# Kernel tuning notes

Hardware: AMD Instinct MI355X
Metric: run time of the kernel (lower is better)

## Reference

```python
import math
import jax, jax.numpy as jnp
from jax import lax

D_MODEL = 1024
BATCH = 4
SEQ = 4096
DEPTH = 2

D_MIX = D_MODEL
RET_WIDTH = D_MIX // 4
SSM_WIDTH = D_MIX // 4
ATT_WIDTH = D_MIX // 2
RET_DK = 64
RET_DV = 64
RET_HEADS = RET_WIDTH // RET_DV
RET_CHUNK = 128
SSM_CPG = 16
SSM_GROUPS = SSM_WIDTH // SSM_CPG
SSM_STATE = 64
ATT_HEAD_DIM = 64
ATT_HEADS = ATT_WIDTH // ATT_HEAD_DIM
ATT_KV_HEADS = 2
ATT_GQ = ATT_HEADS // ATT_KV_HEADS
KV_WIDTH = ATT_KV_HEADS * ATT_HEAD_DIM
ATT_WINDOW = 128
ATT_BLOCK = 128
D_IN = 4 * RET_WIDTH + SSM_WIDTH + ATT_WIDTH + 2 * KV_WIDTH
N_EXPERTS = 16
EXPERT_FF = 2 * D_MODEL
EC_FACTOR = 2
DEEPNORM_ALPHA = (2.0 * DEPTH) ** 0.25
DEEPNORM_BETA = (8.0 * DEPTH) ** -0.25
LN_EPS = 1e-5
NEG_INF = -1e30


def _split_points():
    sizes = (RET_WIDTH, RET_WIDTH, RET_WIDTH, RET_WIDTH, SSM_WIDTH, ATT_WIDTH, KV_WIDTH, KV_WIDTH)
    points, acc = [], 0
    for s in sizes[:-1]:
        acc += s
        points.append(acc)
    return points


def layer_norm(x, g, b):
    xf = x.astype(jnp.float32)
    mu = jnp.mean(xf, axis=-1, keepdims=True)
    var = jnp.mean(jnp.square(xf - mu), axis=-1, keepdims=True)
    y = (xf - mu) * lax.rsqrt(var + LN_EPS) * g.astype(jnp.float32) + b.astype(jnp.float32)
    return y.astype(x.dtype)


def retention(q, k, v, g, theta):
    f32 = jnp.float32
    bsz, seq, _ = q.shape
    nc = seq // RET_CHUNK
    log_gamma = jax.nn.log_sigmoid(theta.astype(f32))
    lg_f, lg_b = log_gamma[0], log_gamma[1]
    shp = (bsz, nc, RET_CHUNK, RET_HEADS, RET_DK)
    qc = q.astype(f32).reshape(shp)
    kc = k.astype(f32).reshape(shp) * RET_DK ** -0.5
    vc = v.astype(f32).reshape(bsz, nc, RET_CHUNK, RET_HEADS, RET_DV)
    pos = jnp.arange(RET_CHUNK, dtype=f32)
    dist = pos[:, None] - pos[None, :]
    adist = jnp.abs(dist)
    dmat = jnp.where(dist >= 0, jnp.exp(lg_f[:, None, None] * adist),
                     jnp.exp(lg_b[:, None, None] * adist))
    scores = jnp.einsum('bcihd,bcjhd->bchij', qc, kc) * dmat
    inner = jnp.einsum('bchij,bcjhe->bcihe', scores, vc)
    w_f = jnp.exp(lg_f[None, :] * (RET_CHUNK - 1 - pos)[:, None])
    w_b = jnp.exp(lg_b[None, :] * pos[:, None])
    kv_f = jnp.einsum('bcjhd,bcjhe->cbhde', kc * w_f[:, :, None], vc)
    kv_b = jnp.einsum('bcjhd,bcjhe->cbhde', kc * w_b[:, :, None], vc)
    dec_f = jnp.exp(lg_f * RET_CHUNK)[None, :, None, None]
    dec_b = jnp.exp(lg_b * RET_CHUNK)[None, :, None, None]
    zero = jnp.zeros((bsz, RET_HEADS, RET_DK, RET_DV), f32)
    _, state_f = lax.scan(lambda s, kv: (dec_f * s + kv, s), zero, kv_f)
    _, state_b = lax.scan(lambda s, kv: (dec_b * s + kv, s), zero, kv_b, reverse=True)
    q_f = qc * jnp.exp(lg_f[None, :] * (pos + 1.0)[:, None])[:, :, None]
    q_b = qc * jnp.exp(lg_b[None, :] * (RET_CHUNK - pos)[:, None])[:, :, None]
    out = (inner + jnp.einsum('bcihd,cbhde->bcihe', q_f, state_f)
           + jnp.einsum('bcihd,cbhde->bcihe', q_b, state_b))
    mu = jnp.mean(out, axis=-1, keepdims=True)
    var = jnp.mean(jnp.square(out - mu), axis=-1, keepdims=True)
    out = ((out - mu) * lax.rsqrt(var + LN_EPS)).reshape(bsz, seq, RET_WIDTH)
    return (jax.nn.silu(g.astype(f32)) * out).astype(q.dtype)


def _ssm_combine(e1, e2):
    a1, b1 = e1
    a2, b2 = e2
    return a2 * a1, a2 * b1 + b2


def s5_mixer(u, lam_re, lam_im, log_step, b_re, b_im, c_re, c_im, d, w_glu, b_glu):
    f32 = jnp.float32
    bsz, seq, _ = u.shape
    lam = lax.complex(lam_re.astype(f32), lam_im.astype(f32))
    step = jnp.exp(log_step.astype(f32))[..., None]
    lam_bar = jnp.exp(lam * step)
    b = lax.complex(b_re.astype(f32), b_im.astype(f32))
    b_bar = ((lam_bar - 1.0) / lam)[..., None] * b[None]
    uf = u.astype(f32)
    ug = uf.reshape(bsz, seq, SSM_GROUPS, SSM_CPG).astype(jnp.complex64)
    bu = jnp.einsum('blgc,rgpc->rblgp', ug, b_bar)
    bu = jnp.stack([bu[0], bu[1][:, ::-1]])
    a = jnp.broadcast_to(lam_bar[:, None, None], bu.shape)
    _, states = lax.associative_scan(_ssm_combine, (a, bu), axis=2)
    states = jnp.stack([states[0], states[1][:, ::-1]])
    c = lax.complex(c_re.astype(f32), c_im.astype(f32))
    y = jnp.einsum('rgcp,rblgp->blgc', c, states).real.reshape(bsz, seq, SSM_WIDTH)
    y = jax.nn.gelu(y + d.astype(f32) * uf)
    gate = jax.nn.sigmoid(y @ w_glu.astype(f32) + b_glu.astype(f32))
    return (y * gate).astype(u.dtype)


def window_sink_attention(q, k, v, sink):
    f32 = jnp.float32
    bsz, seq, _ = q.shape
    nc = seq // ATT_BLOCK
    qb = q.reshape(bsz, nc, ATT_BLOCK, ATT_KV_HEADS, ATT_GQ, ATT_HEAD_DIM) * ATT_HEAD_DIM ** -0.5
    pad = ((0, 0), (1, 1), (0, 0), (0, 0), (0, 0))
    kp = jnp.pad(k.reshape(bsz, nc, ATT_BLOCK, ATT_KV_HEADS, ATT_HEAD_DIM), pad)
    vp = jnp.pad(v.reshape(bsz, nc, ATT_BLOCK, ATT_KV_HEADS, ATT_HEAD_DIM), pad)
    kb = jnp.concatenate([kp[:, :-2], kp[:, 1:-1], kp[:, 2:]], axis=2)
    vb = jnp.concatenate([vp[:, :-2], vp[:, 1:-1], vp[:, 2:]], axis=2)
    scores = jnp.einsum('bcqkgd,bcskd->bckgqs', qb, kb).astype(f32)
    span = jnp.arange(3 * ATT_BLOCK)
    rel = span[None, :] - ATT_BLOCK - jnp.arange(ATT_BLOCK)[:, None]
    spos = jnp.arange(nc)[:, None] * ATT_BLOCK - ATT_BLOCK + span[None, :]
    valid = (jnp.abs(rel) <= ATT_WINDOW)[None] & ((spos >= 0) & (spos < seq))[:, None, :]
    slopes = jnp.exp2(-8.0 * jnp.arange(1, ATT_HEADS + 1, dtype=f32) / ATT_HEADS)
    slopes = slopes.reshape(ATT_KV_HEADS, ATT_GQ)[None, None, :, :, None, None]
    scores = scores - slopes * jnp.abs(rel).astype(f32)
    scores = jnp.where(valid[None, :, None, None], scores, NEG_INF)
    sink_f = sink.astype(f32).reshape(ATT_KV_HEADS, ATT_GQ)[None, None, :, :, None, None]
    m = jnp.maximum(jnp.max(scores, axis=-1, keepdims=True), sink_f)
    p = jnp.exp(scores - m)
    denom = jnp.sum(p, axis=-1, keepdims=True) + jnp.exp(sink_f - m)
    probs = (p / denom).astype(v.dtype)
    out = jnp.einsum('bckgqs,bcskd->bcqkgd', probs, vb)
    return out.reshape(bsz, seq, ATT_WIDTH)


def expert_choice_ffn(x, router_w, w_gate, w_up, w_down):
    bsz, seq, _ = x.shape
    cap = EC_FACTOR * seq // N_EXPERTS
    logits = jnp.einsum('bld,de->ble', x, router_w).astype(jnp.float32)
    aff = jax.nn.softmax(logits, axis=-1)
    gates, idx = lax.top_k(jnp.swapaxes(aff, 1, 2), cap)
    bidx = jnp.arange(bsz)[:, None, None]
    xs = x[bidx, idx]
    hdn = jax.nn.silu(jnp.einsum('becd,edf->becf', xs, w_gate)) * jnp.einsum('becd,edf->becf', xs, w_up)
    out = jnp.einsum('becf,efd->becd', hdn, w_down) * gates[..., None]
    return jnp.zeros_like(x).at[bidx, idx].add(out.astype(x.dtype))


def setup_inputs(seed: int = 0) -> dict:
    key = jax.random.key(seed)
    ks = jax.random.split(key, 26)
    f32 = jnp.float32

    def nrm(k, shape, scale):
        return scale * jax.random.normal(k, shape, f32)

    x = nrm(ks[0], (BATCH, SEQ, D_MODEL), 1.0)
    ln_in_g = 1.0 + nrm(ks[1], (D_MODEL,), 0.02)
    ln_in_b = nrm(ks[2], (D_MODEL,), 0.02)
    col_scale = jnp.concatenate([
        jnp.ones((2 * RET_WIDTH,), f32), jnp.full((RET_WIDTH,), DEEPNORM_BETA, f32),
        jnp.ones((RET_WIDTH + SSM_WIDTH + ATT_WIDTH + KV_WIDTH,), f32),
        jnp.full((KV_WIDTH,), DEEPNORM_BETA, f32)])
    w_in = nrm(ks[3], (DEPTH, D_MODEL, D_IN), D_MODEL ** -0.5) * col_scale
    p_decay = 1.0 - jnp.exp2(-5.0 - jnp.arange(RET_HEADS, dtype=f32))
    ret_theta = jnp.log(p_decay / (1.0 - p_decay))[None, None, :] + nrm(ks[4], (DEPTH, 2, RET_HEADS), 0.05)
    ssm_lambda_re = -0.5 + nrm(ks[5], (DEPTH, 2, SSM_GROUPS, SSM_STATE), 0.01)
    ssm_lambda_im = jnp.pi * jnp.arange(SSM_STATE, dtype=f32) + nrm(ks[6], (DEPTH, 2, SSM_GROUPS, SSM_STATE), 0.01)
    ssm_log_step = jax.random.uniform(ks[7], (DEPTH, 2, SSM_GROUPS), f32, math.log(1e-3), math.log(1e-1))
    ssm_b_re = nrm(ks[8], (DEPTH, SSM_GROUPS, SSM_STATE, SSM_CPG), (2.0 * SSM_CPG) ** -0.5)
    ssm_b_im = nrm(ks[9], (DEPTH, SSM_GROUPS, SSM_STATE, SSM_CPG), (2.0 * SSM_CPG) ** -0.5)
    ssm_c_re = nrm(ks[10], (DEPTH, 2, SSM_GROUPS, SSM_CPG, SSM_STATE), (4.0 * SSM_STATE) ** -0.5)
    ssm_c_im = nrm(ks[11], (DEPTH, 2, SSM_GROUPS, SSM_CPG, SSM_STATE), (4.0 * SSM_STATE) ** -0.5)
    ssm_d = nrm(ks[12], (DEPTH, SSM_WIDTH), 1.0)
    ssm_w_glu = nrm(ks[13], (DEPTH, SSM_WIDTH, SSM_WIDTH), SSM_WIDTH ** -0.5)
    ssm_b_glu = nrm(ks[14], (DEPTH, SSM_WIDTH), 0.02)
    attn_sink = nrm(ks[15], (DEPTH, ATT_HEADS), 1.0)
    w_out = nrm(ks[16], (DEPTH, D_MIX, D_MODEL), D_MIX ** -0.5 * DEEPNORM_BETA)
    ln1_g = 1.0 + nrm(ks[17], (DEPTH, D_MODEL), 0.02)
    ln1_b = nrm(ks[18], (DEPTH, D_MODEL), 0.02)
    router_w = nrm(ks[19], (DEPTH, D_MODEL, N_EXPERTS), D_MODEL ** -0.5)
    exp_w_gate = nrm(ks[20], (DEPTH, N_EXPERTS, D_MODEL, EXPERT_FF), D_MODEL ** -0.5)
    exp_w_up = nrm(ks[21], (DEPTH, N_EXPERTS, D_MODEL, EXPERT_FF), D_MODEL ** -0.5 * DEEPNORM_BETA)
    exp_w_down = nrm(ks[22], (DEPTH, N_EXPERTS, EXPERT_FF, D_MODEL), EXPERT_FF ** -0.5 * DEEPNORM_BETA)
    ln2_g = 1.0 + nrm(ks[23], (DEPTH, D_MODEL), 0.02)
    ln2_b = nrm(ks[24], (DEPTH, D_MODEL), 0.02)
    return {"x": x, "ln_in_g": ln_in_g, "ln_in_b": ln_in_b, "w_in": w_in, "ret_theta": ret_theta,
            "ssm_lambda_re": ssm_lambda_re, "ssm_lambda_im": ssm_lambda_im, "ssm_log_step": ssm_log_step,
            "ssm_b_re": ssm_b_re, "ssm_b_im": ssm_b_im, "ssm_c_re": ssm_c_re, "ssm_c_im": ssm_c_im,
            "ssm_d": ssm_d, "ssm_w_glu": ssm_w_glu, "ssm_b_glu": ssm_b_glu, "attn_sink": attn_sink,
            "w_out": w_out, "ln1_g": ln1_g, "ln1_b": ln1_b, "router_w": router_w,
            "exp_w_gate": exp_w_gate, "exp_w_up": exp_w_up, "exp_w_down": exp_w_down,
            "ln2_g": ln2_g, "ln2_b": ln2_b}


def reference(x, ln_in_g, ln_in_b, w_in, ret_theta, ssm_lambda_re, ssm_lambda_im, ssm_log_step,
              ssm_b_re, ssm_b_im, ssm_c_re, ssm_c_im, ssm_d, ssm_w_glu, ssm_b_glu, attn_sink,
              w_out, ln1_g, ln1_b, router_w, exp_w_gate, exp_w_up, exp_w_down, ln2_g, ln2_b):
# ... rest of the reference not shown
```

## Files before the change

### kernel.hip

```cpp
#include <hip/hip_runtime.h>
#include <hip/hip_cooperative_groups.h>
#include <cstdio>
#include <cstdint>
namespace cg = cooperative_groups;
namespace pg8 {
#define PG8_LAS __attribute__((address_space(3)))
typedef unsigned short bf16_t;
typedef short bf16x8 __attribute__((ext_vector_type(8)));
typedef float f32x4 __attribute__((ext_vector_type(4)));
typedef unsigned u32x4 __attribute__((ext_vector_type(4)));
constexpr int BM = 256, BK = 64, HALF = 128, HTB = HALF * BK * 2  , STAGE_BYTES = 8 * HTB, NXCD = 8, WGM = 8;

__host__ __device__ __forceinline__ int lds_byte(int r, int c) { const int st = (r >> 4) * 2 + (c >> 5), rr = r & 15, cc = c & 31, ob = rr * 64 + cc * 2; return st * 1024 + (ob ^ (((ob >> 9) & 1) << 5)); }
__host__ __device__ __forceinline__ void stage_rc(int b, int& R, int& C) { const int st = b / 1024, sb = b % 1024, swz = sb ^ (((sb >> 9) & 1) << 5); R = (st >> 1) * 16 + swz / 64; C = (st & 1) * 32 + (swz % 64) / 2; }
__host__ __device__ __forceinline__ int perm32(int rho) { const int n = rho >> 4, i = rho & 15; return 8 * (i >> 2) + 4 * n + (i & 3); }

struct Unit { int pm, pn; };
struct Gemm { const bf16_t* A; const bf16_t* Bt; int M, N, K; };

struct StaticOrder {
    int nM, nN, nwg, G, c;
    __host__ __device__ void init(int M, int N, int G_, int c_) { nM = M / BM; nN = N / BM; nwg = nM * nN; G = G_; c = c_; }
    __host__ __device__ bool next(int i, Unit& u) const {
        const long L = (long)i * G + c; if (L >= nwg) return false;
// ... 36 lines not shown
                    *(u32x4*)(rowp + bj * HALF) = w; } }
    }
};
struct EpiResF32 {
    static constexpr bool PERM = false, AFTER_DRAIN = false;
    const bf16_t* base; float* O; int ldc; float alpha;
    __device__ __forceinline__ void operator()(const f32x4 (&acc)[2][2][4][2], const Unit& u, int wr, int wc, int fr, int fq) const {
        const int row0 = u.pm * BM + wr * 64 + fr, col0 = u.pn * BM + wc * 32 + 4 * fq;
#pragma unroll
        for (int ai = 0; ai < 2; ++ai)
#pragma unroll
            for (int m = 0; m < 4; ++m) { const size_t ro = (size_t)(row0 + ai * HALF + m * 16) * ldc + col0;
#pragma unroll
                for (int bj = 0; bj < 2; ++bj)
#pragma unroll
                    for (int n = 0; n < 2; ++n) { const u32x2 bw = *(const u32x2*)(base + ro + bj * HALF + 16 * n);
                        f32x4 b; b[0] = __uint_as_float(bw.x << 16); b[1] = __uint_as_float(bw.x & 0xffff0000u); b[2] = __uint_as_float(bw.y << 16); b[3] = __uint_as_float(bw.y & 0xffff0000u);
                        *(f32x4*)(O + ro + bj * HALF + 16 * n) = b * alpha + acc[ai][bj][m][n]; } }
    }
};
struct EpiSwiGLU {
    static constexpr bool PERM = true, AFTER_DRAIN = false;
    bf16_t* O; int ldc; int ntn;
    __device__ __forceinline__ void operator()(const f32x4 (&acc)[2][2][4][2], const Unit& u, int wr, int wc, int fr, int fq) const {
        const int row0 = u.pm * BM + wr * 64 + fr, col0 = ((u.pn % ntn) * BM + wc * 32 + 8 * fq) >> 1;
#pragma unroll
        for (int ai = 0; ai < 2; ++ai)
#pragma unroll
            for (int m = 0; m < 4; ++m) { bf16_t* rowp = O + (size_t)(row0 + ai * HALF + m * 16) * ldc + col0;
#pragma unroll
                for (int bj = 0; bj < 2; ++bj) { const f32x4 v0 = acc[ai][bj][m][0], v1 = acc[ai][bj][m][1];
                    const float h0 = v0[0] * v0[1] * __builtin_amdgcn_rcpf(1.f + __expf(-v0[0])), h1 = v0[2] * v0[3] * __builtin_amdgcn_rcpf(1.f + __expf(-v0[2]));
                    const float h2 = v1[0] * v1[1] * __builtin_amdgcn_rcpf(1.f + __expf(-v1[0])), h3 = v1[2] * v1[3] * __builtin_amdgcn_rcpf(1.f + __expf(-v1[2]));
                    u32x2 w; w.x = cvt_pk_bf16(h0, h1); w.y = cvt_pk_bf16(h2, h3);
                    *(u32x2*)(rowp + bj * (HALF / 2)) = w; } }
    }
};
struct EpiScaleRow {
    static constexpr bool PERM = true, AFTER_DRAIN = false;
    bf16_t* O; int ldc; int ntn; const float* gate;
    __device__ __forceinline__ void operator()(const f32x4 (&acc)[2][2][4][2], const Unit& u, int wr, int wc, int fr, int fq) const {
        const int row0 = u.pm * BM + wr * 64 + fr, col0 = (u.pn % ntn) * BM + wc * 32 + 8 * fq;
#pragma unroll
        for (int ai = 0; ai < 2; ++ai)
#pragma unroll
            for (int m = 0; m < 4; ++m) { const int row = row0 + ai * HALF + m * 16; const float gsc = gate[row]; bf16_t* rowp = O + (size_t)row * ldc + col0;
#pragma unroll
                for (int bj = 0; bj < 2; ++bj) { const f32x4 v0 = acc[ai][bj][m][0] * gsc, v1 = acc[ai][bj][m][1] * gsc;
                    u32x4 w; w.x = cvt_pk_bf16(v0[0], v0[1]); w.y = cvt_pk_bf16(v0[2], v0[3]); w.z = cvt_pk_bf16(v1[0], v1[1]); w.w = cvt_pk_bf16(v1[2], v1[3]);
                    *(u32x4*)(rowp + bj * HALF) = w; } }
    }
};

template <class Epi, class Sched, bool ALIGN_EPI = false, bool SP2 = false>
__device__ __forceinline__ void gemm_phase(PG8_LAS unsigned char* lds, const Gemm g, const Sched& S, const Epi& E) {
    int tid_ = threadIdx.x; asm volatile("" : "+v"(tid_)); const int tid = tid_, wid = __builtin_amdgcn_readfirstlane(tid >> 6), lane = tid & 63, wr = wid >> 2, wc = wid & 3, fr = lane & 15, fq = lane >> 4;
    const int K = g.K, nt = K / BK;
    unsigned voffA[2], voffB[2];
#pragma unroll
    for (int i = 0; i < 2; ++i) { int R, C; stage_rc(tid * 16 + i * 8192, R, C); const int Rb = Epi::PERM ? ((R & ~31) + perm32(R & 31)) : R;
        voffA[i] = (unsigned)(R * K + C) * 2u; voffB[i] = (unsigned)(Rb * K + C) * 2u; }
    const size_t kstep = (size_t)(BK * 2);
    const size_t hstep = (size_t)HALF * K * 2;
    const size_t tstep = 2 * hstep;
    const unsigned ldsw = (unsigned)wid * 1024u;
    const int aoff = lds_byte(wr * 64 + fr, fq * 8), boff = lds_byte(wc * 32 + fr, fq * 8);
#define PG8_SA(b, h) (((b) * 2 + (h)) * HTB)
#define PG8_SB(b, h) ((4 + (b) * 2 + (h)) * HTB)
#define PG8_STAGE(bufoff, gbase, voff) do { _Pragma("unroll") for (int _i = 0; _i < 2; ++_i) \
        __builtin_amdgcn_global_load_lds((const unsigned*)((const char*)(gbase) + (voff)[_i]), (PG8_LAS unsigned*)(lds + (bufoff) + ldsw + _i * 8192), 16, 0, 0); } while (0)
#define PG8_LDA(dst, b, h) do { _Pragma("unroll") for (int m = 0; m < 4; ++m) _Pragma("unroll") for (int k = 0; k < 2; ++k) dst[m][k] = *(const PG8_LAS bf16x8*)(lds + PG8_SA(b, h) + aoff + m * 2048 + k * 1024); } while (0)
#define PG8_LDB(dst, b, h) do { _Pragma("unroll") for (int n = 0; n < 2; ++n) _Pragma("unroll") for (int k = 0; k < 2; ++k) dst[n][k] = *(const PG8_LAS bf16x8*)(lds + PG8_SB(b, h) + boff + n * 2048 + k * 1024); } while (0)
#define PG8_MMA(ai, bj, At, Bt) do { __builtin_amdgcn_s_setprio(1); _Pragma("unroll") for (int m = 0; m < 4; ++m) _Pragma("unroll") for (int n = 0; n < 2; ++n) _Pragma("unroll") for (int k = 0; k < 2; ++k) \
        acc[ai][bj][m][n] = __builtin_amdgcn_mfma_f32_16x16x32_bf16(Bt[n][k], At[m][k], acc[ai][bj][m][n], 0, 0, 0); __builtin_amdgcn_s_setprio(0); } while (0)
#define PG8_WAIT_V(n) asm volatile("s_waitcnt vmcnt(" #n ")" ::: "memory")
#define PG8_WAIT_L(n) asm volatile("s_waitcnt lgkmcnt(" #n ")" ::: "memory")
#define PG8_BAR __builtin_amdgcn_s_barrier()
#define PG8_SCHED __builtin_amdgcn_sched_barrier(0)
    Unit cur, nxt; int ui = 0;
    if (!S.next(0, cur)) return;
    f32x4 acc[2][2][4][2];
#pragma unroll
    for (int a = 0; a < 2; ++a)
#pragma unroll
        for (int b = 0; b < 2; ++b)
#pragma unroll
            for (int m = 0; m < 4; ++m)
#pragma unroll
                for (int n = 0; n < 2; ++n) acc[a][b][m][n] = (f32x4){0.f, 0.f, 0.f, 0.f};
    bf16x8 At[4][2], B0[2][2], B1[2][2];
    const char* cA = (const char*)g.A + (size_t)cur.pm * tstep; const char* cB = (const char*)g.Bt + (size_t)cur.pn * tstep;
    S.a_ready(cur);
    if constexpr (SP2) {
        PG8_STAGE(PG8_SB(0, 0), cB, voffB); PG8_STAGE(PG8_SB(0, 1), cB + hstep, voffB); PG8_STAGE(PG8_SA(0, 0), cA, voffA); PG8_STAGE(PG8_SA(0, 1), cA + hstep, voffA);
        if (wr == 1) PG8_BAR;
        PG8_WAIT_V(2); PG8_BAR;
        PG8_STAGE(PG8_SB(1, 0), cB + kstep, voffB); PG8_STAGE(PG8_SA(1, 0), cA + kstep, voffA); PG8_STAGE(PG8_SB(1, 1), cB + hstep + kstep, voffB);
        PG8_WAIT_V(6); PG8_BAR;
    } else {
        PG8_STAGE(PG8_SB(0, 0), cB, voffB); PG8_STAGE(PG8_SA(0, 0), cA, voffA); PG8_STAGE(PG8_SB(0, 1), cB + hstep, voffB); PG8_STAGE(PG8_SA(0, 1), cA + hstep, voffA);
        if (wr == 1) PG8_BAR;
        PG8_WAIT_V(4); PG8_BAR;
        PG8_STAGE(PG8_SB(1, 0), cB + kstep, voffB); PG8_STAGE(PG8_SA(1, 0), cA + kstep, voffA); PG8_STAGE(PG8_SB(1, 1), cB + hstep + kstep, voffB);
        PG8_WAIT_V(6); PG8_BAR;
    }
    for (;;) {
        const bool has_next = S.next(ui + 1, nxt);
        const char* nA = has_next ? (const char*)g.A + (size_t)nxt.pm * tstep : cA; const char* nB = has_next ? (const char*)g.Bt + (size_t)nxt.pn * tstep : cB;
        for (int t = 0; t < nt; t += 2) {
            const bool last = (t == nt - 2);
            const char* a1 = cA + (size_t)(t + 1) * kstep;
            const char* a2 = last ? nA : cA + (size_t)(t + 2) * kstep; const char* b2 = last ? nB : cB + (size_t)(t + 2) * kstep;
            const char* a3 = a2 + kstep; const char* b3 = b2 + kstep;
            if (last && has_next) S.a_ready(nxt);
            if constexpr (SP2) {
            PG8_LDB(B0, 0, 0); PG8_LDB(B1, 0, 1); PG8_SCHED; PG8_LDA(At, 0, 0); PG8_STAGE(PG8_SA(1, 1), a1 + hstep, voffA);
            PG8_WAIT_V(8); PG8_WAIT_L(0); PG8_BAR; PG8_MMA(0, 0, At, B0); PG8_MMA(0, 1, At, B1); PG8_BAR; PG8_SCHED;
            PG8_LDA(At, 0, 1); PG8_STAGE(PG8_SB(0, 0), b2, voffB); PG8_STAGE(PG8_SB(0, 1), b2 + hstep, voffB); PG8_STAGE(PG8_SA(0, 0), a2, voffA);
            PG8_WAIT_V(8); PG8_WAIT_L(0); PG8_BAR; PG8_MMA(1, 0, At, B0); PG8_MMA(1, 1, At, B1); PG8_BAR; PG8_SCHED;
            PG8_LDB(B0, 1, 0); PG8_LDB(B1, 1, 1); PG8_SCHED; PG8_LDA(At, 1, 0); PG8_STAGE(PG8_SA(0, 1), a2 + hstep, voffA);
            PG8_WAIT_V(8); PG8_WAIT_L(0); PG8_BAR; PG8_MMA(0, 0, At, B0); PG8_MMA(0, 1, At, B1); PG8_BAR; PG8_SCHED;
            PG8_LDA(At, 1, 1); PG8_STAGE(PG8_SB(1, 0), b3, voffB); PG8_STAGE(PG8_SB(1, 1), b3 + hstep, voffB); PG8_STAGE(PG8_SA(1, 0), a3, voffA);
            PG8_WAIT_V(8); PG8_WAIT_L(0); PG8_BAR; PG8_MMA(1, 0, At, B0); PG8_MMA(1, 1, At, B1); PG8_BAR; PG8_SCHED;
            } else {
            PG8_LDB(B0, 0, 0); PG8_SCHED; PG8_LDA(At, 0, 0); PG8_STAGE(PG8_SA(1, 1), a1 + hstep, voffA);
            PG8_WAIT_L(8); PG8_BAR; PG8_WAIT_L(0); PG8_MMA(0, 0, At, B0); PG8_BAR; PG8_SCHED;
            PG8_LDB(B1, 0, 1); PG8_STAGE(PG8_SB(0, 0), b2, voffB);
            PG8_BAR; PG8_WAIT_L(0); PG8_MMA(0, 1, At, B1); PG8_BAR;
            PG8_LDA(At, 0, 1); PG8_STAGE(PG8_SA(0, 0), a2, voffA);
            PG8_BAR; PG8_WAIT_L(0); PG8_MMA(1, 0, At, B0); PG8_BAR; PG8_SCHED;
            PG8_STAGE(PG8_SB(0, 1), b2 + hstep, voffB);
            PG8_WAIT_V(6); PG8_BAR; PG8_MMA(1, 1, At, B1); PG8_BAR;
            PG8_LDB(B0, 1, 0); PG8_SCHED; PG8_LDA(At, 1, 0); PG8_STAGE(PG8_SA(0, 1), a2 + hstep, voffA);
            PG8_WAIT_L(8); PG8_BAR; PG8_WAIT_L(0); PG8_MMA(0, 0, At, B0); PG8_BAR; PG8_SCHED;
            PG8_LDB(B1, 1, 1); PG8_STAGE(PG8_SB(1, 0), b3, voffB);
            PG8_BAR; PG8_WAIT_L(0); PG8_MMA(0, 1, At, B1); PG8_BAR;
            PG8_LDA(At, 1, 1); PG8_STAGE(PG8_SA(1, 0), a3, voffA);
            PG8_BAR; PG8_WAIT_L(0); PG8_MMA(1, 0, At, B0); PG8_BAR; PG8_SCHED;
            PG8_STAGE(PG8_SB(1, 1), b3 + hstep, voffB);
            PG8_WAIT_V(6); PG8_BAR; PG8_MMA(1, 1, At, B1); PG8_BAR;
            }
        }
        if constexpr (ALIGN_EPI) { if (wr == 0) PG8_BAR; }
        if constexpr (!Epi::AFTER_DRAIN) { E(acc, cur, wr, wc, fr, fq); S.done(cur); }
        if (!has_next) break;
#pragma unroll
        for (int a = 0; a < 2; ++a)
#pragma unroll
            for (int b = 0; b < 2; ++b)
#pragma unroll
                for (int m = 0; m < 4; ++m)
#pragma unroll
                    for (int n = 0; n < 2; ++n) acc[a][b][m][n] = (f32x4){0.f, 0.f, 0.f, 0.f};
        cur = nxt; cA = nA; cB = nB; ++ui;
        if constexpr (ALIGN_EPI) { if (wr == 1) PG8_BAR; }
    }
    PG8_WAIT_V(0);
    if constexpr (!ALIGN_EPI) { if (wr == 0) PG8_BAR; }
    PG8_BAR;
    if constexpr (Epi::AFTER_DRAIN) { E.fused(acc, cur, wr, wc, fr, fq, lds, wid, lane); S.done(cur); }
#undef PG8_SA
#undef PG8_SB
#undef PG8_STAGE
#undef PG8_LDA
#undef PG8_LDB
#undef PG8_MMA
#undef PG8_WAIT_V
#undef PG8_WAIT_L
#undef PG8_BAR
#undef PG8_SCHED
}
}

using pg8::bf16_t; using pg8::bf16x8; using pg8::f32x4; using pg8::u32x4; using pg8::u32x2;
#define LAS __attribute__((address_space(3)))
typedef short bf16x4 __attribute__((ext_vector_type(4)));

constexpr int NB = 4, SEQ = 4096, DM = 1024, MTOK = NB * SEQ, DIN = 2048, NE = 16, FF = 2048, CAP = 512, NROWX = NE * NB * CAP;
constexpr float ALPHA = 1.41421356237309515f, LN_EPS = 1e-5f;
constexpr int NWAVES = 8, NTHR = 512;
constexpr int LDS_BYTES = 147456;
constexpr int S5T = 32, S5NCH = SEQ / S5T;

constexpr size_t MiB = 1u << 20;
constexpr size_t WS_WIN = 0, WS_WOUT = 8 * MiB, WS_WGLU = 12 * MiB, WS_S5TAB = 13 * MiB, WS_AFFT = 14 * MiB, WS_IDX = 15 * MiB, WS_GATE = 16 * MiB, WS_SLOT = 17 * MiB, WS_BAR = 18 * MiB, WS_S5BT = 19 * MiB, WS_S5CT = 20 * MiB;
constexpr size_t WS_WGU = 32 * MiB, WS_WD = 288 * MiB, WS_H32 = 416 * MiB, WS_HBF = 480 * MiB, WS_RA = 512 * MiB  , WS_RB = 576 * MiB  ;
constexpr size_t WS_HDN = 640 * MiB, WS_KVF = 768 * MiB, WS_KVB = 776 * MiB, WS_STF = 784 * MiB, WS_STB = 792 * MiB, WS_S5E = 800 * MiB, WS_S5C = 808 * MiB, WS_END = 816 * MiB;

struct Args { const float* in[25]; float* out; unsigned char* ws; int ph_lo, ph_hi; };

typedef __bf16 bf16x2_hw __attribute__((ext_vector_type(2)));
typedef float f32x2_hw __attribute__((ext_vector_type(2)));
__device__ __forceinline__ unsigned pk2(float lo, float hi) { const f32x2_hw v = {lo, hi}; const bf16x2_hw b = __builtin_convertvector(v, bf16x2_hw); return __builtin_bit_cast(unsigned, b); }
__device__ __forceinline__ unsigned f2bf(float f) { return pk2(f, 0.f) & 0xffffu; }
__device__ __forceinline__ float bflo(unsigned w) { return __uint_as_float(w << 16); }
__device__ __forceinline__ float bfhi(unsigned w) { return __uint_as_float(w & 0xffff0000u); }
__device__ __forceinline__ f32x4 mfma16(bf16x8 a, bf16x8 b, f32x4 c) { return __builtin_amdgcn_mfma_f32_16x16x32_bf16(a, b, c, 0, 0, 0); }
__device__ __forceinline__ float wave_sum(float v) {
#pragma unroll
    for (int o = 1; o < 64; o <<= 1) v += __shfl_xor(v, o);
    return v;
}
__device__ __forceinline__ bf16x8 pack8(const f32x4& a, const f32x4& b) {
    u32x4 w; w.x = pk2(a[0], a[1]); w.y = pk2(a[2], a[3]); w.z = pk2(b[0], b[1]); w.w = pk2(b[2], b[3]);
    return __builtin_bit_cast(bf16x8, w);
}
__device__ __forceinline__ bf16x8 cat8(bf16x4 lo, bf16x4 hi) { bf16x8 r; r[0] = lo[0]; r[1] = lo[1]; r[2] = lo[2]; r[3] = lo[3]; r[4] = hi[0]; r[5] = hi[1]; r[6] = hi[2]; r[7] = hi[3]; return r; }
#define LDS_WAIT() asm volatile("s_waitcnt lgkmcnt(0)" ::: "memory")

struct ConvItem { const float* srcp; bf16_t* dstp; int N; int rstep; };
__device__ __forceinline__ ConvItem conv_decode(const Args& a, int it, int lane) {
    constexpr int I3 = 16384, I4 = 16384, I5 = 16384, I0 = 1024, I1 = 512;
    unsigned char* ws = a.ws;
    const float* src; bf16_t* dst; int K, N, rmul = 1, ro = 0, kb, nb;
    int r = it;
    if (r < I3 + I4) { const int up = r >= I3; r -= up ? I3 : 0; const int mat = r >> 9, q = r & 511; src = (up ? a.in[21] : a.in[20]) + (size_t)mat * DM * FF; dst = (bf16_t*)(ws + WS_WGU) + (size_t)mat * 2 * FF * DM; K = DM; N = FF; rmul = 2; ro = up; kb = q >> 5; nb = q & 31; }
// ... 600 lines not shown
        if ((lane & 3) == 0) afft[(size_t)(b * NE + (lane >> 2)) * SEQ + t] = ex / sum;
    }
    __syncthreads();
}

__device__ __forceinline__ void select_item(int item, const Args& a, LAS unsigned char* lds, int tid) {
    unsigned char* ws = a.ws;
    const int q = item & 3, e = (item >> 2) & 15, b = item >> 6;
    const int lane = tid & 63, wave = tid >> 6;
    LAS unsigned* red = (LAS unsigned*)lds;
    LAS int* sel = (LAS int*)(lds + 1024);
    const float* av = (const float*)(ws + WS_AFFT) + (size_t)(b * NE + e) * SEQ + tid * 8;
    const f32x4 va = *(const f32x4*)av, vb = *(const f32x4*)(av + 4);
    unsigned v[8] = {__float_as_uint(va[0]), __float_as_uint(va[1]), __float_as_uint(va[2]), __float_as_uint(va[3]), __float_as_uint(vb[0]), __float_as_uint(vb[1]), __float_as_uint(vb[2]), __float_as_uint(vb[3])};
    unsigned x = 0u;
    for (int bit = 30; bit >= 0; --bit) {
        const unsigned cand = x | (1u << bit);
        unsigned cnt = 0u;
#pragma unroll
        for (int j = 0; j < 8; ++j) cnt += (unsigned)__popcll(__ballot(v[j] >= cand));
        LAS unsigned* rb = red + (bit & 1) * 8;
        if (lane == 0) rb[wave] = cnt;
        __syncthreads();
        unsigned tot = 0u;
#pragma unroll
        for (int k = 0; k < 8; ++k) tot += rb[k];
        if (tot >= (unsigned)CAP) x = cand;
    }
    unsigned mycnt = 0u;
#pragma unroll
    for (int j = 0; j < 8; ++j) mycnt += (v[j] > x ? 1u : 0u) + (v[j] == x ? 0x10000u : 0u);
    unsigned inc = mycnt;
#pragma unroll
    for (int o = 1; o < 64; o <<= 1) { const unsigned t = __shfl_up(inc, o); if (lane >= o) inc += t; }
    LAS unsigned* wsum = red + 64;
    __syncthreads();
    if (lane == 63) wsum[wave] = inc;
    __syncthreads();
    unsigned wpre = 0u, total = 0u;
#pragma unroll
    for (int k = 0; k < 8; ++k) { const unsigned t = wsum[k]; if (k < wave) wpre += t; total += t; }
    const unsigned excl = wpre + inc - mycnt;
    unsigned gtb = excl & 0xffffu, eqb = excl >> 16;
    const unsigned need = (unsigned)CAP - (total & 0xffffu);
    const int rowbase = (e * NB + b) * CAP;
    int* idx = (int*)(ws + WS_IDX); float* gate = (float*)(ws + WS_GATE); int* slotmap = (int*)(ws + WS_SLOT);
    const bool own_tok = ((tid >> 7) == q);
#pragma unroll
    for (int j = 0; j < 8; ++j) {
        const bool isgt = v[j] > x, iseq = v[j] == x;
        const bool issel = isgt || (iseq && eqb < need);
        const unsigned slot = gtb + (eqb < need ? eqb : need);
        const int tok = b * SEQ + tid * 8 + j;
        if (issel && (int)(slot >> 7) == q) { idx[rowbase + slot] = tok; gate[rowbase + slot] = __uint_as_float(v[j]); sel[slot & 127] = tok; }
        if (own_tok) slotmap[(size_t)tok * NE + e] = issel ? (int)(rowbase + slot) : -1;
        gtb += isgt ? 1u : 0u; eqb += iseq ? 1u : 0u;
    }
    __syncthreads();
    const bf16_t* hbf = (const bf16_t*)(ws + WS_HBF); bf16_t* xs = (bf16_t*)(ws + WS_RA);
#pragma unroll
    for (int hb = 0; hb < 2; ++hb) {
        u32x4 d0[8], d1[8];
#pragma unroll
        for (int i = 0; i < 8; ++i) { const int tok = sel[wave + 8 * (hb * 8 + i)]; const u32x4* src = (const u32x4*)(hbf + (size_t)tok * DM); d0[i] = src[lane]; d1[i] = src[lane + 64]; }
#pragma unroll
        for (int i = 0; i < 8; ++i) { u32x4* dst = (u32x4*)(xs + (size_t)(rowbase + q * 128 + wave + 8 * (hb * 8 + i)) * DM); dst[lane] = d0[i]; dst[lane + 64] = d1[i]; }
    }
    __syncthreads();
}

__device__ __forceinline__ void phase_ln2(const Args& a, int l, int tid) {
    unsigned char* ws = a.ws;
    const int lane = tid & 63, wave = tid >> 6;
    const int gw = blockIdx.x * NWAVES + wave, NGW = gridDim.x * NWAVES;
    const bf16_t* hbf = (const bf16_t*)(ws + WS_HBF); const int* slotmap = (const int*)(ws + WS_SLOT); const bf16_t* contrib = (const bf16_t*)(ws + WS_RB);
    const bool last = (l == 1);
    u32x2 vn[4]; int slot_n = -1;
    if (gw < MTOK) {
#pragma unroll
        for (int j = 0; j < 4; ++j) vn[j] = ((const u32x2*)(hbf + (size_t)gw * DM))[lane + 64 * j];
        slot_n = slotmap[(size_t)gw * NE + (lane & 15)];
    }
    for (int m = gw; m < MTOK; m += NGW) {
        f32x4 v[4];
#pragma unroll
        for (int j = 0; j < 4; ++j) { v[j][0] = bflo(vn[j].x) * ALPHA; v[j][1] = bfhi(vn[j].x) * ALPHA; v[j][2] = bflo(vn[j].y) * ALPHA; v[j][3] = bfhi(vn[j].y) * ALPHA; }
        const int myslot = slot_n;
        unsigned bal = (unsigned)(__ballot(myslot >= 0) & 0xffffull);
        int r0 = -1, r1 = -1, r2 = -1, r3 = -1;
        if (bal) { r0 = __shfl(myslot, __builtin_ctz(bal)); bal &= bal - 1; }
        if (bal) { r1 = __shfl(myslot, __builtin_ctz(bal)); bal &= bal - 1; }
        if (bal) { r2 = __shfl(myslot, __builtin_ctz(bal)); bal &= bal - 1; }
        if (bal) { r3 = __shfl(myslot, __builtin_ctz(bal)); bal &= bal - 1; }
        u32x2 c0[4], c1[4], c2[4], c3[4];
#pragma unroll
        for (int j = 0; j < 4; ++j) { c0[j] = (u32x2){0u, 0u}; c1[j] = c0[j]; c2[j] = c0[j]; c3[j] = c0[j]; }
        if (r0 >= 0) {
#pragma unroll
            for (int j = 0; j < 4; ++j) c0[j] = ((const u32x2*)(contrib + (size_t)r0 * DM))[lane + 64 * j]; }
        if (r1 >= 0) {
#pragma unroll
            for (int j = 0; j < 4; ++j) c1[j] = ((const u32x2*)(contrib + (size_t)r1 * DM))[lane + 64 * j]; }
        if (r2 >= 0) {
#pragma unroll
            for (int j = 0; j < 4; ++j) c2[j] = ((const u32x2*)(contrib + (size_t)r2 * DM))[lane + 64 * j]; }
        if (r3 >= 0) {
#pragma unroll
            for (int j = 0; j < 4; ++j) c3[j] = ((const u32x2*)(contrib + (size_t)r3 * DM))[lane + 64 * j]; }
        if (m + NGW < MTOK) {
#pragma unroll
            for (int j = 0; j < 4; ++j) vn[j] = ((const u32x2*)(hbf + (size_t)(m + NGW) * DM))[lane + 64 * j];
            slot_n = slotmap[(size_t)(m + NGW) * NE + (lane & 15)];
        }
#pragma unroll
        for (int j = 0; j < 4; ++j) {
            v[j][0] += bflo(c0[j].x); v[j][1] += bfhi(c0[j].x); v[j][2] += bflo(c0[j].y); v[j][3] += bfhi(c0[j].y);
            v[j][0] += bflo(c1[j].x); v[j][1] += bfhi(c1[j].x); v[j][2] += bflo(c1[j].y); v[j][3] += bfhi(c1[j].y);
            v[j][0] += bflo(c2[j].x); v[j][1] += bfhi(c2[j].x); v[j][2] += bflo(c2[j].y); v[j][3] += bfhi(c2[j].y);
            v[j][0] += bflo(c3[j].x); v[j][1] += bfhi(c3[j].x); v[j][2] += bflo(c3[j].y); v[j][3] += bfhi(c3[j].y);
// ... 74 lines not shown
        } else {
            XB_SPIN(xb_ld(&bar[XB_XGEN(b.x)]) == gen, bar);
            __builtin_amdgcn_fence(__ATOMIC_ACQUIRE, "agent");
            asm volatile("s_waitcnt vmcnt(0)" ::: "memory");
        }
    }
    __syncthreads();
}

constexpr int NPHASES = 21;
#ifndef REP_MASK
#define REP_MASK 0
#endif
template <int L, int K>
__device__ __forceinline__ void run_phase(const Args& a, LAS unsigned char* lds, int tid) {
    unsigned char* ws = a.ws;
    constexpr int l = L;
    bf16_t* proj = (bf16_t*)(ws + WS_RA); bf16_t* mix = (bf16_t*)(ws + WS_RB);
    if constexpr (K == 0) {
        pg8::Gemm g{(const bf16_t*)(ws + WS_HBF), (const bf16_t*)(ws + WS_WIN) + (size_t)l * DIN * DM, MTOK, DIN, DM};
        pg8::StaticOrder S; S.init(MTOK, DIN, (int)gridDim.x, (int)blockIdx.x);
        pg8::EpiStoreBf16 E{proj, DIN};
        pg8::gemm_phase<pg8::EpiStoreBf16, pg8::StaticOrder, true, true>(lds, g, S, E);
    } else if constexpr (K == 1) {
        const float* tab = (const float*)(ws + WS_S5TAB) + (size_t)l * 2048 * 8;
        constexpr int XB = ((REP_MASK >> 11) & 1) ? 512 : ((REP_MASK >> 12) & 1) ? 256 : ((REP_MASK >> 13) & 1) ? 512 : 0, XOFF = ((REP_MASK >> 11) & 1) ? 0 : ((REP_MASK >> 12) & 1) ? 512 : 768;
        for (int it0 = blockIdx.x; it0 < 1280 + XB; it0 += gridDim.x) {
            const int it = it0 < 1280 ? it0 : it0 - 1280 + XOFF;
            if (it < 512) s5e_item(it, proj, tab, (const bf16_t*)(ws + WS_S5BT) + (size_t)l * 4096 * 32, (float*)(ws + WS_S5E), lds, tid);
            else if (it < 768) attn_item(it - 512, proj, mix, a.in[15] + l * 8, lds, tid);
            else retkv_item(it - 768, proj, (float*)(ws + WS_KVF), (float*)(ws + WS_KVB), a.in[4] + l * 8, lds, tid);
        }
    } else if constexpr (K == 2) {
        phase_scan(a, l, tid);
    } else if constexpr (K == 3) {
        const float* tab = (const float*)(ws + WS_S5TAB) + (size_t)l * 2048 * 8;
        constexpr int XD = ((REP_MASK >> 14) & 3) ? 512 : 0, XOFD = ((REP_MASK >> 14) & 1) ? 0 : 512;
        for (int it0 = blockIdx.x; it0 < 1024 + XD; it0 += gridDim.x) {
            const int it = it0 < 1024 ? it0 : it0 - 1024 + XOFD;
            if (it < 512) s5out_item(it, proj, tab, (const bf16_t*)(ws + WS_S5BT) + (size_t)l * 4096 * 32, (const bf16_t*)(ws + WS_S5CT) + (size_t)l * 65536, a.in[12] + l * 256,
                                     (const bf16_t*)(ws + WS_WGLU) + (size_t)l * 65536, a.in[14] + l * 256, (const float*)(ws + WS_S5C), mix, lds, tid);
            else retout_item(it - 512, proj, (const float*)(ws + WS_STF), (const float*)(ws + WS_STB), mix, a.in[4] + l * 8, lds, tid);
        }
    } else if constexpr (K == 4) {
        pg8::Gemm g{mix, (const bf16_t*)(ws + WS_WOUT) + (size_t)l * DM * DM, MTOK, DM, DM};
        pg8::StaticOrder S; S.init(MTOK, DM, (int)gridDim.x, (int)blockIdx.x);
        pg8::EpiResF32 E{(const bf16_t*)(ws + WS_HBF), (float*)(ws + WS_RA), DM, ALPHA};
        pg8::gemm_phase<pg8::EpiResF32, pg8::StaticOrder, true, true>(lds, g, S, E);
    } else if constexpr (K == 5) {
        phase_ln1_router(a, l, lds, tid);
    } else if constexpr (K == 6) {
        for (int it = blockIdx.x; it < 256; it += gridDim.x) select_item(it, a, lds, tid);
    } else if constexpr (K == 7) {
        pg8::Gemm g{(const bf16_t*)(ws + WS_RA), (const bf16_t*)(ws + WS_WGU) + (size_t)l * NE * 2 * FF * DM, NROWX, NE * 2 * FF, DM};
        pg8::GroupedOrder S; S.init(16, (int)gridDim.x, (int)blockIdx.x);
        pg8::EpiSwiGLU E{(bf16_t*)(ws + WS_HDN), FF, 16};
        pg8::gemm_phase<pg8::EpiSwiGLU, pg8::GroupedOrder, true, true>(lds, g, S, E);
    } else if constexpr (K == 8) {
        pg8::Gemm g{(const bf16_t*)(ws + WS_HDN), (const bf16_t*)(ws + WS_WD) + (size_t)l * NE * DM * FF, NROWX, NE * DM, FF};
        pg8::GroupedOrder S; S.init(4, (int)gridDim.x, (int)blockIdx.x);
        pg8::EpiScaleRow E{(bf16_t*)(ws + WS_RB), DM, 4, (const float*)(ws + WS_GATE)};
        pg8::gemm_phase<pg8::EpiScaleRow, pg8::GroupedOrder, true, true>(lds, g, S, E);
    } else {
        phase_ln2(a, l, tid);
    }
}
__global__ void __launch_bounds__(NTHR, 2) fwd_kernel(Args a) {
    extern __shared__ __attribute__((aligned(16))) unsigned char lds_raw[];
    LAS unsigned char* lds = (LAS unsigned char*)lds_raw;
    cg::grid_group grid = cg::this_grid();
    const int lo = a.ph_lo, hi = a.ph_hi;
    volatile LAS unsigned* bst = (volatile LAS unsigned*)(lds + LDS_BYTES - 64);
    if (threadIdx.x < 16) bst[threadIdx.x] = 0u;
    __syncthreads();
    XcdBarrier bar = xcd_barrier_post((unsigned*)(a.ws + WS_BAR), bst);
    if (hi > 1000) grid.sync();
#define PH_BEGIN(ph) if (lo <= (ph) && (ph) < hi) { int tid = threadIdx.x; asm volatile("" : "+v"(tid));
#define PH_END(ph) if ((ph) + 1 < hi) xcd_barrier(bar); }
    PH_BEGIN(0) for (int rep = 0; rep <= ((REP_MASK >> 10) & 1); ++rep) phase_p0(a, lds, tid); PH_END(0)
#define LAYER(L) \
    PH_BEGIN(1 + 10 * L + 0) for (int rep = 0; rep <= ((REP_MASK >> 0) & 1); ++rep) run_phase<L, 0>(a, lds, tid); PH_END(1 + 10 * L + 0) \
    PH_BEGIN(1 + 10 * L + 1) for (int rep = 0; rep <= ((REP_MASK >> 1) & 1); ++rep) run_phase<L, 1>(a, lds, tid); PH_END(1 + 10 * L + 1) \
    PH_BEGIN(1 + 10 * L + 2) for (int rep = 0; rep <= ((REP_MASK >> 2) & 1); ++rep) run_phase<L, 2>(a, lds, tid); PH_END(1 + 10 * L + 2) \
    PH_BEGIN(1 + 10 * L + 3) for (int rep = 0; rep <= ((REP_MASK >> 3) & 1); ++rep) run_phase<L, 3>(a, lds, tid); PH_END(1 + 10 * L + 3) \
    PH_BEGIN(1 + 10 * L + 4) for (int rep = 0; rep <= ((REP_MASK >> 4) & 1); ++rep) run_phase<L, 4>(a, lds, tid); PH_END(1 + 10 * L + 4) \
    PH_BEGIN(1 + 10 * L + 5) for (int rep = 0; rep <= ((REP_MASK >> 5) & 1); ++rep) run_phase<L, 5>(a, lds, tid); PH_END(1 + 10 * L + 5) \
    PH_BEGIN(1 + 10 * L + 6) for (int rep = 0; rep <= ((REP_MASK >> 6) & 1); ++rep) run_phase<L, 6>(a, lds, tid); PH_END(1 + 10 * L + 6) \
    PH_BEGIN(1 + 10 * L + 7) for (int rep = 0; rep <= ((REP_MASK >> 7) & 1); ++rep) run_phase<L, 7>(a, lds, tid); PH_END(1 + 10 * L + 7) \
    PH_BEGIN(1 + 10 * L + 8) for (int rep = 0; rep <= ((REP_MASK >> 8) & 1); ++rep) run_phase<L, 8>(a, lds, tid); PH_END(1 + 10 * L + 8) \
    PH_BEGIN(1 + 10 * L + 9) for (int rep = 0; rep <= (((REP_MASK >> 9) & 1) && L == 1 ? 1 : 0); ++rep) run_phase<L, 9>(a, lds, tid); PH_END(1 + 10 * L + 9)
    LAYER(0)
    LAYER(1)
#undef LAYER
#undef PH_BEGIN
#undef PH_END
}

#ifndef ONE_LAUNCH
#define ONE_LAUNCH 1
#endif
extern "C" void kernel_launch(void* const* d_in, const int* in_sizes, int n_in, void* d_out, int out_size, void* d_ws, size_t ws_size, hipStream_t stream) {
    static int grid = 0;
    if (grid == 0) {
        if (n_in != 25 || ws_size < WS_END) { fprintf(stderr, "kernel_launch: unexpected problem (n_in %d, ws %zu)\n", n_in, ws_size); grid = -1; return; }
        int dev = 0, cus = 0, per_cu = 0;
        (void)hipGetDevice(&dev);
        (void)hipDeviceGetAttribute(&cus, hipDeviceAttributeMultiprocessorCount, dev);
        if (hipFuncSetAttribute((const void*)fwd_kernel, hipFuncAttributeMaxDynamicSharedMemorySize, LDS_BYTES) != hipSuccess) { fprintf(stderr, "kernel_launch: hipFuncSetAttribute failed\n"); grid = -1; return; }
        if (hipOccupancyMaxActiveBlocksPerMultiprocessor(&per_cu, (const void*)fwd_kernel, NTHR, LDS_BYTES) != hipSuccess || per_cu < 1) { fprintf(stderr, "kernel_launch: occupancy query says %d\n", per_cu); per_cu = 1; }
        (void)hipGetLastError();
// ... 21 lines not shown
```

Baseline: 1.730 ms.

## Fuse expert token gather into gate/up GEMM A-operand loads

Removes the explicit copy of the selected tokens' hidden rows into a packed buffer during expert selection. The gate/up GEMM now loads its A tiles directly from the hidden-state buffer through per-row token indices, computing the gathered offsets per tile and prefetching the next tile's offsets. This saves one write and one read of the gathered activations plus their memory traffic. The cost is scattered row reads, which may coalesce worse and get fewer L2 hits, and some extra index arithmetic in the pipelined loop.

```diff
diff --git a/kernel.hip b/kernel.hip
--- a/kernel.hip
+++ b/kernel.hip
@@ -112,14 +112,21 @@
     }
 };
 
-template <class Epi, class Sched, bool ALIGN_EPI = false, bool SP2 = false>
-__device__ __forceinline__ void gemm_phase(PG8_LAS unsigned char* lds, const Gemm g, const Sched& S, const Epi& E) {
+template <class Epi, class Sched, bool ALIGN_EPI = false, bool SP2 = false, bool GATHER = false>
+__device__ __forceinline__ void gemm_phase(PG8_LAS unsigned char* lds, const Gemm g, const Sched& S, const Epi& E, const int* __restrict__ rowidx = nullptr) {
+    static_assert(!GATHER || SP2, "GATHER is implemented for the SP2 loop");
     int tid_ = threadIdx.x; asm volatile("" : "+v"(tid_)); const int tid = tid_, wid = __builtin_amdgcn_readfirstlane(tid >> 6), lane = tid & 63, wr = wid >> 2, wc = wid & 3, fr = lane & 15, fq = lane >> 4;
     const int K = g.K, nt = K / BK;
     unsigned voffA[2], voffB[2];
 #pragma unroll
     for (int i = 0; i < 2; ++i) { int R, C; stage_rc(tid * 16 + i * 8192, R, C); const int Rb = Epi::PERM ? ((R & ~31) + perm32(R & 31)) : R;
         voffA[i] = (unsigned)(R * K + C) * 2u; voffB[i] = (unsigned)(Rb * K + C) * 2u; }
+    int gR[2], gCc[2];
+#pragma unroll
+    for (int i = 0; i < 2; ++i) { int R, C; stage_rc(tid * 16 + i * 8192, R, C); gR[i] = R; gCc[i] = C * 2; }
+    unsigned gC[2][2], gN[2][2];
+#define PG8_GOFF(dst, pmv) do { _Pragma("unroll") for (int _h = 0; _h < 2; ++_h) _Pragma("unroll") for (int _i = 0; _i < 2; ++_i) \
+        dst[_h][_i] = (unsigned)rowidx[(pmv) * BM + _h * HALF + gR[_i]] * (unsigned)(K * 2) + (unsigned)gCc[_i]; } while (0)
     const size_t kstep = (size_t)(BK * 2);
     const size_t hstep = (size_t)HALF * K * 2;
     const size_t tstep = 2 * hstep;
@@ -129,6 +136,8 @@
 #define PG8_SB(b, h) ((4 + (b) * 2 + (h)) * HTB)
 #define PG8_STAGE(bufoff, gbase, voff) do { _Pragma("unroll") for (int _i = 0; _i < 2; ++_i) \
         __builtin_amdgcn_global_load_lds((const unsigned*)((const char*)(gbase) + (voff)[_i]), (PG8_LAS unsigned*)(lds + (bufoff) + ldsw + _i * 8192), 16, 0, 0); } while (0)
+#define PG8_STAGE_A(bufoff, gbase, h, nx) do { if constexpr (GATHER) { unsigned _o[2]; _o[0] = (nx) ? gN[h][0] : gC[h][0]; _o[1] = (nx) ? gN[h][1] : gC[h][1]; PG8_STAGE(bufoff, gbase, _o); } \
+        else { PG8_STAGE(bufoff, (gbase) + (h) * hstep, voffA); } } while (0)
 #define PG8_LDA(dst, b, h) do { _Pragma("unroll") for (int m = 0; m < 4; ++m) _Pragma("unroll") for (int k = 0; k < 2; ++k) dst[m][k] = *(const PG8_LAS bf16x8*)(lds + PG8_SA(b, h) + aoff + m * 2048 + k * 1024); } while (0)
 #define PG8_LDB(dst, b, h) do { _Pragma("unroll") for (int n = 0; n < 2; ++n) _Pragma("unroll") for (int k = 0; k < 2; ++k) dst[n][k] = *(const PG8_LAS bf16x8*)(lds + PG8_SB(b, h) + boff + n * 2048 + k * 1024); } while (0)
 #define PG8_MMA(ai, bj, At, Bt) do { __builtin_amdgcn_s_setprio(1); _Pragma("unroll") for (int m = 0; m < 4; ++m) _Pragma("unroll") for (int n = 0; n < 2; ++n) _Pragma("unroll") for (int k = 0; k < 2; ++k) \
@@ -149,13 +158,14 @@
 #pragma unroll
                 for (int n = 0; n < 2; ++n) acc[a][b][m][n] = (f32x4){0.f, 0.f, 0.f, 0.f};
     bf16x8 At[4][2], B0[2][2], B1[2][2];
-    const char* cA = (const char*)g.A + (size_t)cur.pm * tstep; const char* cB = (const char*)g.Bt + (size_t)cur.pn * tstep;
+    const char* cA = GATHER ? (const char*)g.A : (const char*)g.A + (size_t)cur.pm * tstep; const char* cB = (const char*)g.Bt + (size_t)cur.pn * tstep;
+    if constexpr (GATHER) { PG8_GOFF(gC, cur.pm); PG8_GOFF(gN, cur.pm); }
     S.a_ready(cur);
     if constexpr (SP2) {
-        PG8_STAGE(PG8_SB(0, 0), cB, voffB); PG8_STAGE(PG8_SB(0, 1), cB + hstep, voffB); PG8_STAGE(PG8_SA(0, 0), cA, voffA); PG8_STAGE(PG8_SA(0, 1), cA + hstep, voffA);
+        PG8_STAGE(PG8_SB(0, 0), cB, voffB); PG8_STAGE(PG8_SB(0, 1), cB + hstep, voffB); PG8_STAGE_A(PG8_SA(0, 0), cA, 0, false); PG8_STAGE_A(PG8_SA(0, 1), cA, 1, false);
         if (wr == 1) PG8_BAR;
         PG8_WAIT_V(2); PG8_BAR;
-        PG8_STAGE(PG8_SB(1, 0), cB + kstep, voffB); PG8_STAGE(PG8_SA(1, 0), cA + kstep, voffA); PG8_STAGE(PG8_SB(1, 1), cB + hstep + kstep, voffB);
+        PG8_STAGE(PG8_SB(1, 0), cB + kstep, voffB); PG8_STAGE_A(PG8_SA(1, 0), cA + kstep, 0, false); PG8_STAGE(PG8_SB(1, 1), cB + hstep + kstep, voffB);
         PG8_WAIT_V(6); PG8_BAR;
     } else {
         PG8_STAGE(PG8_SB(0, 0), cB, voffB); PG8_STAGE(PG8_SA(0, 0), cA, voffA); PG8_STAGE(PG8_SB(0, 1), cB + hstep, voffB); PG8_STAGE(PG8_SA(0, 1), cA + hstep, voffA);
@@ -166,7 +176,8 @@
     }
     for (;;) {
         const bool has_next = S.next(ui + 1, nxt);
-        const char* nA = has_next ? (const char*)g.A + (size_t)nxt.pm * tstep : cA; const char* nB = has_next ? (const char*)g.Bt + (size_t)nxt.pn * tstep : cB;
+        const char* nA = GATHER ? cA : (has_next ? (const char*)g.A + (size_t)nxt.pm * tstep : cA); const char* nB = has_next ? (const char*)g.Bt + (size_t)nxt.pn * tstep : cB;
+        if constexpr (GATHER) { if (has_next) PG8_GOFF(gN, nxt.pm); }
         for (int t = 0; t < nt; t += 2) {
             const bool last = (t == nt - 2);
             const char* a1 = cA + (size_t)(t + 1) * kstep;
@@ -174,13 +185,13 @@
             const char* a3 = a2 + kstep; const char* b3 = b2 + kstep;
             if (last && has_next) S.a_ready(nxt);
             if constexpr (SP2) {
-            PG8_LDB(B0, 0, 0); PG8_LDB(B1, 0, 1); PG8_SCHED; PG8_LDA(At, 0, 0); PG8_STAGE(PG8_SA(1, 1), a1 + hstep, voffA);
+            PG8_LDB(B0, 0, 0); PG8_LDB(B1, 0, 1); PG8_SCHED; PG8_LDA(At, 0, 0); PG8_STAGE_A(PG8_SA(1, 1), a1, 1, false);
             PG8_WAIT_V(8); PG8_WAIT_L(0); PG8_BAR; PG8_MMA(0, 0, At, B0); PG8_MMA(0, 1, At, B1); PG8_BAR; PG8_SCHED;
-            PG8_LDA(At, 0, 1); PG8_STAGE(PG8_SB(0, 0), b2, voffB); PG8_STAGE(PG8_SB(0, 1), b2 + hstep, voffB); PG8_STAGE(PG8_SA(0, 0), a2, voffA);
+            PG8_LDA(At, 0, 1); PG8_STAGE(PG8_SB(0, 0), b2, voffB); PG8_STAGE(PG8_SB(0, 1), b2 + hstep, voffB); PG8_STAGE_A(PG8_SA(0, 0), a2, 0, last);
             PG8_WAIT_V(8); PG8_WAIT_L(0); PG8_BAR; PG8_MMA(1, 0, At, B0); PG8_MMA(1, 1, At, B1); PG8_BAR; PG8_SCHED;
-            PG8_LDB(B0, 1, 0); PG8_LDB(B1, 1, 1); PG8_SCHED; PG8_LDA(At, 1, 0); PG8_STAGE(PG8_SA(0, 1), a2 + hstep, voffA);
+            PG8_LDB(B0, 1, 0); PG8_LDB(B1, 1, 1); PG8_SCHED; PG8_LDA(At, 1, 0); PG8_STAGE_A(PG8_SA(0, 1), a2, 1, last);
             PG8_WAIT_V(8); PG8_WAIT_L(0); PG8_BAR; PG8_MMA(0, 0, At, B0); PG8_MMA(0, 1, At, B1); PG8_BAR; PG8_SCHED;
-            PG8_LDA(At, 1, 1); PG8_STAGE(PG8_SB(1, 0), b3, voffB); PG8_STAGE(PG8_SB(1, 1), b3 + hstep, voffB); PG8_STAGE(PG8_SA(1, 0), a3, voffA);
+            PG8_LDA(At, 1, 1); PG8_STAGE(PG8_SB(1, 0), b3, voffB); PG8_STAGE(PG8_SB(1, 1), b3 + hstep, voffB); PG8_STAGE_A(PG8_SA(1, 0), a3, 0, last);
             PG8_WAIT_V(8); PG8_WAIT_L(0); PG8_BAR; PG8_MMA(1, 0, At, B0); PG8_MMA(1, 1, At, B1); PG8_BAR; PG8_SCHED;
             } else {
             PG8_LDB(B0, 0, 0); PG8_SCHED; PG8_LDA(At, 0, 0); PG8_STAGE(PG8_SA(1, 1), a1 + hstep, voffA);
@@ -213,6 +224,7 @@
 #pragma unroll
                     for (int n = 0; n < 2; ++n) acc[a][b][m][n] = (f32x4){0.f, 0.f, 0.f, 0.f};
         cur = nxt; cA = nA; cB = nB; ++ui;
+        if constexpr (GATHER) { _Pragma("unroll") for (int _h = 0; _h < 2; ++_h) _Pragma("unroll") for (int _i = 0; _i < 2; ++_i) gC[_h][_i] = gN[_h][_i]; }
         if constexpr (ALIGN_EPI) { if (wr == 1) PG8_BAR; }
     }
     PG8_WAIT_V(0);
@@ -222,6 +234,8 @@
 #undef PG8_SA
 #undef PG8_SB
 #undef PG8_STAGE
+#undef PG8_STAGE_A
+#undef PG8_GOFF
 #undef PG8_LDA
 #undef PG8_LDB
 #undef PG8_MMA
@@ -928,19 +942,9 @@
         const bool issel = isgt || (iseq && eqb < need);
         const unsigned slot = gtb + (eqb < need ? eqb : need);
         const int tok = b * SEQ + tid * 8 + j;
-        if (issel && (int)(slot >> 7) == q) { idx[rowbase + slot] = tok; gate[rowbase + slot] = __uint_as_float(v[j]); sel[slot & 127] = tok; }
+        if (issel && (int)(slot >> 7) == q) { idx[rowbase + slot] = tok; gate[rowbase + slot] = __uint_as_float(v[j]); }
         if (own_tok) slotmap[(size_t)tok * NE + e] = issel ? (int)(rowbase + slot) : -1;
         gtb += isgt ? 1u : 0u; eqb += iseq ? 1u : 0u;
-    }
-    __syncthreads();
-    const bf16_t* hbf = (const bf16_t*)(ws + WS_HBF); bf16_t* xs = (bf16_t*)(ws + WS_RA);
-#pragma unroll
-    for (int hb = 0; hb < 2; ++hb) {
-        u32x4 d0[8], d1[8];
-#pragma unroll
-        for (int i = 0; i < 8; ++i) { const int tok = sel[wave + 8 * (hb * 8 + i)]; const u32x4* src = (const u32x4*)(hbf + (size_t)tok * DM); d0[i] = src[lane]; d1[i] = src[lane + 64]; }
-#pragma unroll
-        for (int i = 0; i < 8; ++i) { u32x4* dst = (u32x4*)(xs + (size_t)(rowbase + q * 128 + wave + 8 * (hb * 8 + i)) * DM); dst[lane] = d0[i]; dst[lane + 64] = d1[i]; }
     }
     __syncthreads();
 }
@@ -1121,10 +1125,10 @@
     } else if constexpr (K == 6) {
         for (int it = blockIdx.x; it < 256; it += gridDim.x) select_item(it, a, lds, tid);
     } else if constexpr (K == 7) {
-        pg8::Gemm g{(const bf16_t*)(ws + WS_RA), (const bf16_t*)(ws + WS_WGU) + (size_t)l * NE * 2 * FF * DM, NROWX, NE * 2 * FF, DM};
+        pg8::Gemm g{(const bf16_t*)(ws + WS_HBF), (const bf16_t*)(ws + WS_WGU) + (size_t)l * NE * 2 * FF * DM, NROWX, NE * 2 * FF, DM};
         pg8::GroupedOrder S; S.init(16, (int)gridDim.x, (int)blockIdx.x);
         pg8::EpiSwiGLU E{(bf16_t*)(ws + WS_HDN), FF, 16};
-        pg8::gemm_phase<pg8::EpiSwiGLU, pg8::GroupedOrder, true, true>(lds, g, S, E);
+        pg8::gemm_phase<pg8::EpiSwiGLU, pg8::GroupedOrder, true, true, true>(lds, g, S, E, (const int*)(ws + WS_IDX));
     } else if constexpr (K == 8) {
         pg8::Gemm g{(const bf16_t*)(ws + WS_HDN), (const bf16_t*)(ws + WS_WD) + (size_t)l * NE * DM * FF, NROWX, NE * DM, FF};
         pg8::GroupedOrder S; S.init(4, (int)gridDim.x, (int)blockIdx.x);
```

New measurement: 1.714 ms. About the same (-0.9%).
